# Performance work log

Measured on AMD Instinct MI355X. Metric: run time of the kernel, lower is better.

The kernel has to match this reference:

```python
import math
import jax, jax.numpy as jnp
from jax import lax
import numpy as np

D_MODEL = 1024
BATCH = 4
SEQ = 4096
DEPTH = 4

N_MIXERS = 2
N_NSA_LAYERS = (DEPTH + 1) // 2
N_DIFF_LAYERS = DEPTH // 2
HEAD_DIM = 64
ROPE_DIM = HEAD_DIM // 4
ROPE_THETA = 500000.0
NSA_HEADS = D_MODEL // HEAD_DIM
NSA_GROUPS = 4
NSA_HPG = NSA_HEADS // NSA_GROUPS
CMP_BLOCK = 32
CMP_STRIDE = 16
CMP_HIDDEN = 2 * HEAD_DIM
SEL_BLOCK = 64
SEL_TOPK = 16
WINDOW = 512
NSA_Q_CHUNK = 64
NSA_Q_W = NSA_HEADS * HEAD_DIM
NSA_KV_W = NSA_GROUPS * HEAD_DIM
NSA_IN = NSA_Q_W + 6 * NSA_KV_W + 3 * NSA_HEADS
DIFF_HEADS = D_MODEL // (2 * HEAD_DIM)
DIFF_V_DIM = 2 * HEAD_DIM
DIFF_W = DIFF_HEADS * 2 * HEAD_DIM
DIFF_IN = 3 * DIFF_W
ATT_BLOCK = 128
D_FF = 4 * D_MODEL
EPS = 1e-6
NEG_INF = -1e30
SEL_FORCE = 1e6


def rms_norm(x, g):
    xf = x.astype(jnp.float32)
    y = xf * lax.rsqrt(jnp.mean(xf * xf, axis=-1, keepdims=True) + EPS)
    return (y * g.astype(jnp.float32)).astype(x.dtype)


def rope_tables(positions):
    inv = ROPE_THETA ** (-jnp.arange(0, ROPE_DIM, 2, dtype=jnp.float32) / ROPE_DIM)
    ang = positions.astype(jnp.float32)[..., None] * inv
    return jnp.cos(ang), jnp.sin(ang)


def apply_partial_rope(x, cos, sin):
    half = ROPE_DIM // 2
    shape = cos.shape[:2] + (1,) * (x.ndim - 3) + cos.shape[-1:]
    c = cos.reshape(shape)
    s = sin.reshape(shape)
    x1 = x[..., :half].astype(jnp.float32)
    x2 = x[..., half:ROPE_DIM].astype(jnp.float32)
    rot = jnp.concatenate([x1 * c - x2 * s, x2 * c + x1 * s], axis=-1).astype(x.dtype)
    return jnp.concatenate([rot, x[..., ROPE_DIM:]], axis=-1)


def masked_softmax(s, mask):
    return jax.nn.softmax(jnp.where(mask, s, NEG_INF), axis=-1) * mask


def compress_blocks(blk, pe, w1, w2):
    B, NC = blk.shape[:2]
    z = (blk + pe[:, None, :]).transpose(0, 1, 3, 2, 4).reshape(B, NC, NSA_GROUPS, CMP_BLOCK * HEAD_DIM)
    return jax.nn.silu(z @ w1) @ w2


def nsa_mixer(h, cos, sin, w_in, b_gate, q_gain, k_gain, pe_k, w_ck1, w_ck2, pe_v, w_cv1, w_cv2, w_out):
    B, S, _ = h.shape
    G, HPG, dh = NSA_GROUPS, NSA_HPG, HEAD_DIM
    scale = 1.0 / math.sqrt(dh)
    sizes = [NSA_Q_W] + [NSA_KV_W] * 6 + [3 * NSA_HEADS]
    q, kc, vc, ks, vs, kw, vw, gl = jnp.split(h @ w_in, list(np.cumsum(sizes)[:-1]), axis=-1)
    q = rms_norm(q.reshape(B, S, NSA_HEADS, dh), q_gain)
    q_rot = apply_partial_rope(q, cos, sin)
    q_cmp = q.reshape(B, S, G, HPG, dh).transpose(0, 2, 3, 1, 4)
    q_rot = q_rot.reshape(B, S, G, HPG, dh).transpose(0, 2, 3, 1, 4)
    gates = jax.nn.sigmoid(gl.astype(jnp.float32) + b_gate.astype(jnp.float32)).reshape(B, S, NSA_HEADS, 3)

    n_cmp = (S - CMP_BLOCK) // CMP_STRIDE + 1
    idx = jnp.arange(n_cmp)[:, None] * CMP_STRIDE + jnp.arange(CMP_BLOCK)[None, :]
    kc = kc.reshape(B, S, G, dh)
    vc = vc.reshape(B, S, G, dh)
    k_cmp = rms_norm(compress_blocks(kc[:, idx], pe_k, w_ck1, w_ck2), k_gain[0]).transpose(0, 2, 1, 3)
    v_cmp = compress_blocks(vc[:, idx], pe_v, w_cv1, w_cv2).transpose(0, 2, 1, 3)
    cmp_start = jnp.arange(n_cmp) * CMP_STRIDE
    cmp_end = cmp_start + CMP_BLOCK - 1
    n_sel = S // SEL_BLOCK
    top_n = min(SEL_TOPK, n_sel)
    sel_start = jnp.arange(n_sel) * SEL_BLOCK
    overlap = ((cmp_start[:, None] <= sel_start[None, :] + SEL_BLOCK - 1)
               & (cmp_end[:, None] >= sel_start[None, :])).astype(jnp.float32)

    ks = apply_partial_rope(rms_norm(ks.reshape(B, S, G, dh), k_gain[1]), cos, sin)
    ks_blk = ks.transpose(0, 2, 1, 3).reshape(B, G, n_sel, SEL_BLOCK, dh)
    vs_blk = vs.reshape(B, S, G, dh).transpose(0, 2, 1, 3).reshape(B, G, n_sel, SEL_BLOCK, dh)
    kw = apply_partial_rope(rms_norm(kw.reshape(B, S, G, dh), k_gain[2]), cos, sin)
    pad = ((0, 0), (0, 0), (WINDOW, 0), (0, 0))
    kw_pad = jnp.pad(kw.transpose(0, 2, 1, 3), pad)
    vw_pad = jnp.pad(vw.reshape(B, S, G, dh).transpose(0, 2, 1, 3), pad)
    b_idx = jnp.arange(B)[:, None, None, None]
    g_idx = jnp.arange(G)[None, :, None, None]
    blk_ids = jnp.arange(n_sel)
    QC = NSA_Q_CHUNK

    def chunk(ci):
        s0 = ci * QC
        t = s0 + jnp.arange(QC)
        qc_ = lax.dynamic_slice_in_dim(q_cmp, s0, QC, axis=3)
        qr_ = lax.dynamic_slice_in_dim(q_rot, s0, QC, axis=3)
        sc = jnp.einsum('bghqd,bgcd->bghqc', qc_, k_cmp).astype(jnp.float32) * scale
        pc = masked_softmax(sc, cmp_end[None, :] <= t[:, None])
        o_cmp = jnp.einsum('bghqc,bgcd->bghqd', pc.astype(v_cmp.dtype), v_cmp)
        imp = jnp.einsum('bghqc,cs->bgqs', pc, overlap)
        bt = (t // SEL_BLOCK)[:, None]
        valid = blk_ids[None, :] <= bt
        forced = (blk_ids[None, :] == 0) | (blk_ids[None, :] == bt) | (blk_ids[None, :] == bt - 1)
        imp = jnp.where(forced, SEL_FORCE, jnp.where(valid, imp, -1.0))
        _, sel = lax.top_k(imp, top_n)
        kg = ks_blk[b_idx, g_idx, sel]
        vg = vs_blk[b_idx, g_idx, sel]
        ss = jnp.einsum('bghqd,bgqnld->bghqnl', qr_, kg).astype(jnp.float32) * scale
        tok = sel[..., None] * SEL_BLOCK + jnp.arange(SEL_BLOCK)
        ms = (tok <= t[:, None, None])[:, :, None]
        shp = ss.shape
        ps = masked_softmax(ss.reshape(shp[:4] + (top_n * SEL_BLOCK,)),
                            ms.reshape(ms.shape[:4] + (top_n * SEL_BLOCK,))).reshape(shp)
        o_sel = jnp.einsum('bghqnl,bgqnld->bghqd', ps.astype(vg.dtype), vg)
        kw_ = lax.dynamic_slice_in_dim(kw_pad, s0, WINDOW + QC, axis=2)
        vw_ = lax.dynamic_slice_in_dim(vw_pad, s0, WINDOW + QC, axis=2)
        kpos = s0 - WINDOW + jnp.arange(WINDOW + QC)
        mw = (kpos[None, :] <= t[:, None]) & (kpos[None, :] > t[:, None] - WINDOW) & (kpos[None, :] >= 0)
        sw = jnp.einsum('bghqd,bgkd->bghqk', qr_, kw_).astype(jnp.float32) * scale
        o_win = jnp.einsum('bghqk,bgkd->bghqd', masked_softmax(sw, mw).astype(vw_.dtype), vw_)
        g = lax.dynamic_slice_in_dim(gates, s0, QC, axis=1)
        g = g.reshape(B, QC, G, HPG, 3).transpose(0, 2, 3, 1, 4).astype(o_win.dtype)
        o = g[..., 0:1] * o_cmp + g[..., 1:2] * o_sel + g[..., 2:3] * o_win
        return o.transpose(0, 3, 1, 2, 4).reshape(B, QC, NSA_Q_W)

    outs = lax.map(chunk, jnp.arange(S // QC))
    return outs.transpose(1, 0, 2, 3).reshape(B, S, NSA_Q_W) @ w_out


def diff_mixer(h, cos, sin, layer_depth, w_in, q_gain, k_gain, lq1, lk1, lq2, lk2, subln_g, w_out):
    B, S, _ = h.shape
    dh = HEAD_DIM
    scale = 1.0 / math.sqrt(dh)
    q, k, v = jnp.split(h @ w_in, [DIFF_W, 2 * DIFF_W], axis=-1)
    q = apply_partial_rope(rms_norm(q.reshape(B, S, DIFF_HEADS, 2, dh), q_gain), cos, sin)
    k = apply_partial_rope(rms_norm(k.reshape(B, S, DIFF_HEADS, 2, dh), k_gain), cos, sin)
    q = q.transpose(0, 2, 3, 1, 4)
    k = k.transpose(0, 2, 3, 1, 4)
    v = v.reshape(B, S, DIFF_HEADS, DIFF_V_DIM).transpose(0, 2, 1, 3)
    lam_init = 0.8 - 0.6 * math.exp(-0.3 * (layer_depth - 1))
    lam = (jnp.exp(jnp.sum(lq1.astype(jnp.float32) * lk1.astype(jnp.float32)))
           - jnp.exp(jnp.sum(lq2.astype(jnp.float32) * lk2.astype(jnp.float32))) + lam_init)
    kpos = jnp.arange(S)

    def block(bi):
        s0 = bi * ATT_BLOCK
        qb = lax.dynamic_slice_in_dim(q, s0, ATT_BLOCK, axis=3)
        s = jnp.einsum('bhcqd,bhckd->bhcqk', qb, k).astype(jnp.float32) * scale
        t = s0 + jnp.arange(ATT_BLOCK)
        p = masked_softmax(s, kpos[None, :] <= t[:, None])
        a = p[:, :, 0] - lam * p[:, :, 1]
        o = jnp.einsum('bhqk,bhkd->bhqd', a.astype(v.dtype), v)
        o = rms_norm(o, subln_g) * (1.0 - lam_init)
        return o.transpose(0, 2, 1, 3).reshape(B, ATT_BLOCK, DIFF_W)

    outs = lax.map(block, jnp.arange(S // ATT_BLOCK))
    return outs.transpose(1, 0, 2, 3).reshape(B, S, DIFF_W) @ w_out


def setup_inputs(seed: int = 0) -> dict:
    key = jax.random.key(seed)
    ks = iter(jax.random.split(key, 32))
    D = D_MODEL

    def nrm(shape, scale):
        return jax.random.normal(next(ks), shape, jnp.float32) * scale

    def gain(shape):
        return 1.0 + nrm(shape, 0.02)

    x = nrm((BATCH, SEQ, D), 1.0)
    c = nrm((BATCH, D), 1.0)
    offsets = jax.random.randint(next(ks), (BATCH, 1), 0, 1024, dtype=jnp.int32)
    positions = (offsets + jnp.arange(SEQ, dtype=jnp.int32)[None, :]).astype(jnp.int32)
    NL, NDF = N_NSA_LAYERS, N_DIFF_LAYERS
    return {
        'x': x, 'c': c, 'positions': positions,
        'ln_mix_g': gain((DEPTH, D)), 'ln_mlp_g': gain((DEPTH, D)),
        'w_ada': nrm((DEPTH, D, 6 * D), D ** -0.5), 'b_ada': nrm((DEPTH, 6 * D), 0.01),
        'w_mlp_in': nrm((DEPTH, D, D_FF), D ** -0.5), 'w_mlp_out': nrm((DEPTH, D_FF, D), D_FF ** -0.5),
        'nsa_w_in': nrm((NL, D, NSA_IN), D ** -0.5), 'nsa_b_gate': nrm((NL, 3 * NSA_HEADS), 0.01),
        'nsa_q_gain': gain((NL, HEAD_DIM)), 'nsa_k_gain': gain((NL, 3, HEAD_DIM)),
        'nsa_pe_k': nrm((NL, CMP_BLOCK, HEAD_DIM), 0.1),
        'nsa_w_ck1': nrm((NL, CMP_BLOCK * HEAD_DIM, CMP_HIDDEN), (CMP_BLOCK * HEAD_DIM) ** -0.5),
        'nsa_w_ck2': nrm((NL, CMP_HIDDEN, HEAD_DIM), CMP_HIDDEN ** -0.5),
        'nsa_pe_v': nrm((NL, CMP_BLOCK, HEAD_DIM), 0.1),
        'nsa_w_cv1': nrm((NL, CMP_BLOCK * HEAD_DIM, CMP_HIDDEN), (CMP_BLOCK * HEAD_DIM) ** -0.5),
        'nsa_w_cv2': nrm((NL, CMP_HIDDEN, HEAD_DIM), CMP_HIDDEN ** -0.5),
        'nsa_w_out': nrm((NL, NSA_Q_W, D), NSA_Q_W ** -0.5),
        'diff_w_in': nrm((NDF, D, DIFF_IN), D ** -0.5),
        'diff_q_gain': gain((NDF, HEAD_DIM)), 'diff_k_gain': gain((NDF, HEAD_DIM)),
        'diff_lq1': nrm((NDF, HEAD_DIM), 0.1), 'diff_lk1': nrm((NDF, HEAD_DIM), 0.1),
        'diff_lq2': nrm((NDF, HEAD_DIM), 0.1), 'diff_lk2': nrm((NDF, HEAD_DIM), 0.1),
        'diff_subln_g': gain((NDF, DIFF_V_DIM)),
        'diff_w_out': nrm((NDF, DIFF_W, D), DIFF_W ** -0.5),
    }


def reference(x, c, positions, ln_mix_g, ln_mlp_g, w_ada, b_ada, w_mlp_in, w_mlp_out,
              nsa_w_in, nsa_b_gate, nsa_q_gain, nsa_k_gain, nsa_pe_k, nsa_w_ck1, nsa_w_ck2,
              nsa_pe_v, nsa_w_cv1, nsa_w_cv2, nsa_w_out,
              diff_w_in, diff_q_gain, diff_k_gain, diff_lq1, diff_lk1, diff_lq2, diff_lk2,
              diff_subln_g, diff_w_out):
# ... rest of the reference not shown
```

## Files before the change

kernel.hip:

```cpp
#include <hip/hip_runtime.h>
#include <hip/hip_cooperative_groups.h>
#include <hip/hip_bf16.h>
#include <cstdio>
#include <cstdint>
#include <cstring>
#include <utility>
namespace cg = cooperative_groups;

typedef unsigned short bf16_t;
typedef unsigned long long u64;

constexpr int D = 1024, NB = 4, S = 4096, T = NB * S, DFF = 4096;
constexpr int NSA_IN = 2608, NSA_P = 2816, DIFF_IN = 3072;
constexpr float EPS = 1e-6f;
constexpr float C2 = 0.125f * 1.4426950408889634f;
constexpr int NTHR = 512;
constexpr int LDS_BYTES = 147456;

constexpr size_t MiB = 1u << 20;
constexpr size_t WS_CTL = 0, CTL_ZERO_BYTES = 1 * MiB;
constexpr int CW_BAR = 4096;
constexpr int MISC_OFF = LDS_BYTES - 64;
constexpr size_t WS_MOD = 1 * MiB;
constexpr size_t WS_ROPE = 2 * MiB;
// ... 652 lines not shown
    const int jk = it >> 7, jj = jk >> 1, kv = jk & 1;
    transpose_item((kv ? P(nsa_w_cv1) : P(nsa_w_ck1)) + (size_t)jj * 2048 * 128, 2048, 128, 128, (bf16_t*)(P(ws) + WS_W1T) + (size_t)jk * 128 * 2048, scr, it & 127, lane);
  }
}
__device__ __forceinline__ void ph_cmp_bias(unsigned char* lds) {
  float* red = (float*)lds;
  const int tid = tid_(), n = tid & 127, ks = tid >> 7;
  for (int jk = bid_(); jk < 4; jk += gdim_()) {
    const int jj = jk >> 1, kv = jk & 1;
    const float* pe = (kv ? P(nsa_pe_v) : P(nsa_pe_k)) + jj * 2048; const float* w1 = (kv ? P(nsa_w_cv1) : P(nsa_w_ck1)) + (size_t)jj * 2048 * 128;
    float a = 0.f;
#pragma unroll 16
    for (int k = ks * 512; k < ks * 512 + 512; ++k) a += pe[k] * w1[(size_t)k * 128 + n];
    __syncthreads();
    red[ks * 128 + n] = a;
    __syncthreads();
    if (tid < 128) ((float*)(P(ws) + WS_SMALL))[64 + jk * 128 + tid] = red[tid] + red[128 + tid] + red[256 + tid] + red[384 + tid];
  }
}

__device__ __forceinline__ void ph_norm(const float* xin, const float* gvec, const float* mod  , int sh_off, int sc_off, bf16_t* H) {
  const int tid = tid_(), lane = tid & 63, wave = tid >> 6;
  for (int m = bid_() * 8 + wave; m < T; m += gdim_() * 8) {
    const int b = m >> 12;
    const float4* xr = (const float4*)(xin + (size_t)m * D) + lane;
    float4 v[4]; float ss = 0.f;
#pragma unroll
    for (int j = 0; j < 4; ++j) { v[j] = xr[64 * j]; ss += (v[j].x * v[j].x + v[j].y * v[j].y) + (v[j].z * v[j].z + v[j].w * v[j].w); }
    ss = wave_sum(ss);
    const float rstd = 1.0f / sqrtf(ss * (1.0f / D) + EPS);
#pragma unroll
    for (int j = 0; j < 4; ++j) {
      const int col = 4 * lane + 256 * j;
      const float4 g = *(const float4*)(gvec + col), sc = *(const float4*)(mod + (size_t)b * 6144 + sc_off + col), sh = *(const float4*)(mod + (size_t)b * 6144 + sh_off + col);
      const float h0 = v[j].x * rstd * g.x * (1.f + sc.x) + sh.x, h1 = v[j].y * rstd * g.y * (1.f + sc.y) + sh.y;
      const float h2 = v[j].z * rstd * g.z * (1.f + sc.z) + sh.z, h3 = v[j].w * rstd * g.w * (1.f + sc.w) + sh.w;
      uint2 o; o.x = pk2(h0, h1); o.y = pk2(h2, h3);
      *(uint2*)(H + (size_t)m * D + col) = o;
    }
  }
}

struct EpiStore { bf16_t* O; int ld; int relu2;
  __device__ __forceinline__ void operator()(int row, int col, const float* v) const {
    float a = v[0], b = v[1], c = v[2], d = v[3];
    if (relu2) { a = fmaxf(a, 0.f); a *= a; b = fmaxf(b, 0.f); b *= b; c = fmaxf(c, 0.f); c *= c; d = fmaxf(d, 0.f); d *= d; }
    uint2 o; o.x = pk2(a, b); o.y = pk2(c, d); *(uint2*)(O + (size_t)row * ld + col) = o; } };
struct EpiResid { const float* xin; float* xout; const float* gate;
  __device__ __forceinline__ void operator()(int row, int col, const float* v) const {
    const int b = row >> 12; const float4 g = *(const float4*)(gate + (size_t)b * 6144 + col); const float4 xi = *(const float4*)(xin + (size_t)row * D + col);
    float4 o; o.x = xi.x + g.x * v[0]; o.y = xi.y + g.y * v[1]; o.z = xi.z + g.z * v[2]; o.w = xi.w + g.w * v[3];
    *(float4*)(xout + (size_t)row * D + col) = o; } };

template <class Epi>
__device__ __forceinline__ void gemm_naive(const bf16_t* A, int lda, const float* W, int N, int K, unsigned char* lds, const Epi& E) {
  asm volatile("" : "+s"(N), "+s"(K), "+s"(lda));
  float* As = (float*)lds;
  float* Bs = As + 16 * 132;
  const int tid = tid_(), tx = tid & 31, ty = tid >> 5;
  const int nN = (N + 127) / 128, nM = T / 128;
  const int ar = tid >> 2, ak = (tid & 3) * 4, bk = tid >> 5, bc = (tid & 31) * 4;
  for (int u = bid_(); u < nM * nN; u += gdim_()) {
    const int pm = u / nN, pn = u % nN;
    float acc[8][4];
#pragma unroll
    for (int i = 0; i < 8; ++i) { acc[i][0] = 0.f; acc[i][1] = 0.f; acc[i][2] = 0.f; acc[i][3] = 0.f; }
    const bf16_t* Ap = A + (size_t)(pm * 128 + ar) * lda + ak;
    const int wcol = pn * 128 + bc; const bool bok = wcol < N;
    const float* Wp = W + (size_t)bk * N + (bok ? wcol : 0);
    for (int k0 = 0; k0 < K; k0 += 16) {
      const uint2 av = *(const uint2*)(Ap + k0);
      float4 bv = *(const float4*)(Wp + (size_t)k0 * N);
      if (!bok) bv = make_float4(0.f, 0.f, 0.f, 0.f);
      __syncthreads();
      As[(ak + 0) * 132 + ar] = bf2f(av.x & 0xffffu); As[(ak + 1) * 132 + ar] = bf2f(av.x >> 16);
      As[(ak + 2) * 132 + ar] = bf2f(av.y & 0xffffu); As[(ak + 3) * 132 + ar] = bf2f(av.y >> 16);
      *(float4*)(Bs + bk * 128 + bc) = bv;
      __syncthreads();
#pragma unroll
      for (int k = 0; k < 16; ++k) {
        const float4 a0 = *(const float4*)(As + k * 132 + ty * 8), a1 = *(const float4*)(As + k * 132 + ty * 8 + 4);
        const float4 b = *(const float4*)(Bs + k * 128 + tx * 4);
        const float a[8] = {a0.x, a0.y, a0.z, a0.w, a1.x, a1.y, a1.z, a1.w};
#pragma unroll
        for (int i = 0; i < 8; ++i) { acc[i][0] += a[i] * b.x; acc[i][1] += a[i] * b.y; acc[i][2] += a[i] * b.z; acc[i][3] += a[i] * b.w; }
      }
    }
    const int col = pn * 128 + tx * 4;
    if (col < N) {
#pragma unroll
      for (int i = 0; i < 8; ++i) E(pm * 128 + ty * 8 + i, col, acc[i]);
    }
  }
}

__device__ __forceinline__ void head_norm_rope(const float* v, const float* gain, const float* cs  , int sub, float* vn, float* vr) {
  float ss = 0.f;
#pragma unroll
  for (int i = 0; i < 8; ++i) ss += v[i] * v[i];
  ss += __shfl_xor(ss, 1); ss += __shfl_xor(ss, 2); ss += __shfl_xor(ss, 4);
  const float rstd = 1.0f / sqrtf(ss * (1.0f / 64.0f) + EPS);
#pragma unroll
  for (int i = 0; i < 8; ++i) vn[i] = v[i] * rstd * gain[sub * 8 + i];
#pragma unroll
  for (int i = 0; i < 8; ++i) {
    const float other = __shfl_xor(vn[i], 1);
    const float c = cs[i], s = cs[8 + i];
    float r = vn[i];
    if (sub == 0) r = vn[i] * c - other * s;
    else if (sub == 1) r = vn[i] * c + other * s;
    vr[i] = r;
  }
}

__device__ __forceinline__ void ph_post_diff(int j, bf16_t* PROJ) {
  const int tid = tid_(), lane = tid & 63, wave = tid >> 6, sub = lane & 7;
  const float* rope = (const float*)(P(ws) + WS_ROPE);
  for (int m = bid_() * 8 + wave; m < T; m += gdim_() * 8) {
    const float* cs = rope + (size_t)m * 16;
#pragma unroll
    for (int it = 0; it < 4; ++it) {
      bf16_t* ptr = PROJ + (size_t)m * DIFF_IN + it * 512 + lane * 8;
      float v[8], vn[8], vr[8]; unpack8(*(const uint4*)ptr, v);
      const float* gain = (it < 2) ? (P(diff_q_gain) + j * 64) : (P(diff_k_gain) + j * 64);
      head_norm_rope(v, gain, cs, sub, vn, vr);
      const float sc = (it < 2) ? C2 : 1.0f;
#pragma unroll
      for (int i = 0; i < 8; ++i) vr[i] *= sc;
      *(uint4*)ptr = pack8(vr);
    }
  }
}
__device__ __forceinline__ void ph_post_nsa(int j, bf16_t* PROJ, bf16_t* QC) {
  const int tid = tid_(), lane = tid & 63, wave = tid >> 6, sub = lane & 7;
  const float* rope = (const float*)(P(ws) + WS_ROPE);
  for (int m = bid_() * 8 + wave; m < T; m += gdim_() * 8) {
    const float* cs = rope + (size_t)m * 16;
#pragma unroll
    for (int it = 0; it < 2; ++it) {
      bf16_t* ptr = PROJ + (size_t)m * NSA_P + it * 512 + lane * 8;
      float v[8], vn[8], vr[8]; unpack8(*(const uint4*)ptr, v);
      head_norm_rope(v, P(nsa_q_gain) + j * 64, cs, sub, vn, vr);
#pragma unroll
      for (int i = 0; i < 8; ++i) { vr[i] *= C2; vn[i] *= C2; }
      *(uint4*)ptr = pack8(vr);
      *(uint4*)(QC + (size_t)m * D + it * 512 + lane * 8) = pack8(vn);
    }
    {
      const int hi = lane >> 5;
      bf16_t* ptr = PROJ + (size_t)m * NSA_P + (hi ? 2048 : 1536) + (lane & 31) * 8;
      float v[8], vn[8], vr[8]; unpack8(*(const uint4*)ptr, v);
      head_norm_rope(v, P(nsa_k_gain) + j * 192 + (hi ? 128 : 64), cs, sub, vn, vr);
      *(uint4*)ptr = pack8(vr);
    }
  }
}

template <int DV, int MODE>
__device__ __forceinline__ void attn_naive_unit(int b, int qc, const bf16_t* Qp, int ldq, const bf16_t* Kp, const bf16_t* Vp, int ldkv, bf16_t* Op, int ldo, const u64* selmask, unsigned char* lds) {
  constexpr int DVS = DV / 8;
  float* Ks = (float*)lds;
  float* Vs = Ks + 64 * 64;
  const int tid = tid_(), qi = tid & 63, sl = tid >> 6;
  const int qabs = qc * 64 + qi;
  const size_t rowq = (size_t)b * S + qabs;
  float q[64];
#pragma unroll
  for (int i = 0; i < 8; ++i) unpack8(*(const uint4*)(Qp + rowq * ldq + i * 8), q + i * 8);
  float m = -INFINITY, l = 0.f, o[DVS];
#pragma unroll
  for (int i = 0; i < DVS; ++i) o[i] = 0.f;
  u64 msk = 0ull; if (MODE == 1) msk = selmask[qabs];
  const int t_lo = (MODE == 2) ? (qc > 8 ? qc - 8 : 0) : 0;
  for (int tt = t_lo; tt <= qc; ++tt) {
    __syncthreads();
    { const int key = tid >> 3, ch = tid & 7; float f[8];
      unpack8(*(const uint4*)(Kp + ((size_t)b * S + tt * 64 + key) * ldkv + ch * 8), f);
#pragma unroll
      for (int i = 0; i < 8; ++i) Ks[key * 64 + ch * 8 + i] = f[i];
#pragma unroll
      for (int r = 0; r < DV / 64; ++r) {
        unpack8(*(const uint4*)(Vp + ((size_t)b * S + tt * 64 + key) * ldkv + r * 64 + ch * 8), f);
#pragma unroll
        for (int i = 0; i < 8; ++i) Vs[key * DV + r * 64 + ch * 8 + i] = f[i];
      } }
    __syncthreads();
    const bool tile_on = (MODE == 1) ? (((msk >> tt) & 1ull) != 0ull) : true;
    if (tile_on) {
      for (int jk = 0; jk < 64; ++jk) {
        const int key = tt * 64 + jk;
        bool valid = key <= qabs; if (MODE == 2) valid = valid && (key > qabs - 512);
        if (valid) {
          float s = 0.f;
#pragma unroll
          for (int d = 0; d < 64; d += 4) { const float4 kk = *(const float4*)(Ks + jk * 64 + d); s += q[d] * kk.x + q[d + 1] * kk.y + q[d + 2] * kk.z + q[d + 3] * kk.w; }
          const float mn = fmaxf(m, s); const float sc = exp2f(m - mn), pp = exp2f(s - mn);
          l = l * sc + pp;
#pragma unroll
          for (int i = 0; i < DVS; ++i) o[i] = o[i] * sc + pp * Vs[jk * DV + sl * DVS + i];
          m = mn;
        }
      }
    }
  }
  const float inv = l > 0.f ? 1.0f / l : 0.f;
  bf16_t* op = Op + rowq * ldo + sl * DVS;
  if (DVS == 8) { float r[8];
#pragma unroll
    for (int i = 0; i < 8; ++i) r[i] = o[i] * inv;
    *(uint4*)op = pack8(r);
  } else {
#pragma unroll
    for (int h2 = 0; h2 < DVS / 8; ++h2) { float r[8];
#pragma unroll
      for (int i = 0; i < 8; ++i) r[i] = o[h2 * 8 + i] * inv;
      *(uint4*)(op + h2 * 8) = pack8(r); }
  }
}

__device__ __forceinline__ void ph_attn_diff(unsigned char* lds) {
  const bf16_t* PROJ = (const bf16_t*)(P(ws) + WS_PROJ); bf16_t* ATT = (bf16_t*)(P(ws) + WS_ATT);
  const int NU = NB * 64 * 16;
  for (int u = bid_(); u < NU; u += gdim_()) {
    const int vh = u & 15, qc = 63 - ((u >> 4) & 63), b = u >> 10;
    const int h8 = vh >> 1, c = vh & 1;
    attn_naive_unit<128, 0>(b, qc, PROJ + vh * 64, DIFF_IN, PROJ + 1024 + vh * 64, PROJ + 2048 + h8 * 128, DIFF_IN, ATT + c * 1024 + h8 * 128, 2048, nullptr, lds);
  }
}
__device__ __forceinline__ void ph_attn_sel(unsigned char* lds) {
  const bf16_t* PROJ = (const bf16_t*)(P(ws) + WS_PROJ); bf16_t* OSEL = (bf16_t*)(P(ws) + WS_ATT + 32 * MiB);
  const u64* SEL = (const u64*)(P(ws) + WS_SEL);
  const int NU = NB * 64 * 16;
  for (int u = bid_(); u < NU; u += gdim_()) {
    const int hd = u & 15, qc = 63 - ((u >> 4) & 63), b = u >> 10, g = hd >> 2;
    attn_naive_unit<64, 1>(b, qc, PROJ + hd * 64, NSA_P, PROJ + 1536 + g * 64, PROJ + 1792 + g * 64, NSA_P, OSEL + hd * 64, D, SEL + (size_t)(b * 4 + g) * S, lds);
  }
}
__device__ __forceinline__ void ph_attn_win(unsigned char* lds) {
  const bf16_t* PROJ = (const bf16_t*)(P(ws) + WS_PROJ); bf16_t* OWIN = (bf16_t*)(P(ws) + WS_ATT + 64 * MiB);
  const int NU = NB * 64 * 16;
  for (int u = bid_(); u < NU; u += gdim_()) {
    const int hd = u & 15, qc = (u >> 4) & 63, b = u >> 10, g = hd >> 2;
    attn_naive_unit<64, 2>(b, qc, PROJ + hd * 64, NSA_P, PROJ + 2048 + g * 64, PROJ + 2304 + g * 64, NSA_P, OWIN + hd * 64, D, nullptr, lds);
  }
}

__device__ __forceinline__ void ph_compress(int j, unsigned char* lds) {
  typedef short bf16x8_t __attribute__((ext_vector_type(8))); typedef float f32x16_t __attribute__((ext_vector_type(16)));
  const bf16_t* PROJ = (const bf16_t*)(P(ws) + WS_PROJ);
  unsigned char* Xb = lds;
  float* part = (float*)(lds + 67584);
  float* hid = part + 2 * 32 * 128;
  const int tid = tid_(), lane = tid & 63, wave = tid >> 6, r = lane & 31, h = lane >> 5, nb = wave & 3, kh = wave >> 2;
  for (int it = bid_(); it < 256; it += gdim_()) {
    const int rt = it & 7, kv = (it >> 3) & 1, bg = it >> 4, b = bg >> 2, g = bg & 3;
    const bf16_t* W1T = (const bf16_t*)(P(ws) + WS_W1T) + (size_t)(j * 2 + kv) * 128 * 2048;
    const float* w2 = (kv ? P(nsa_w_cv2) : P(nsa_w_ck2)) + (size_t)j * 128 * 64;
    const int colbase = (kv ? 1280 : 1024) + g * 64;
    __syncthreads();
    for (int i = tid; i < 528 * 8; i += NTHR) { const int tk = i >> 3, ch = i & 7, tok = 512 * rt + tk;
      uint4 v = make_uint4(0u, 0u, 0u, 0u); if (tok < S) v = *(const uint4*)(PROJ + ((size_t)b * S + tok) * NSA_P + colbase + ch * 8);
      *(uint4*)(Xb + tk * 128 + ((ch ^ ((tk >> 4) & 7)) * 16)) = v; }
    __syncthreads();
    f32x16_t acc;
#pragma unroll
    for (int q = 0; q < 16; ++q) acc[q] = 0.f;
    const bf16_t* wrow = W1T + (size_t)(nb * 32 + r) * 2048 + 8 * h;
#pragma unroll 2
    for (int l = 16 * kh; l < 16 * kh + 16; ++l) {
      const int tk = 16 * r + l; const unsigned char* xr = Xb + tk * 128; const int sw = (tk >> 4) & 7;
#pragma unroll
      for (int dq = 0; dq < 4; ++dq) {
        const bf16x8_t av = *(const bf16x8_t*)(xr + (((2 * dq + h) ^ sw) * 16));
        const bf16x8_t bv = *(const bf16x8_t*)(wrow + l * 64 + 16 * dq);
        acc = __builtin_amdgcn_mfma_f32_32x32x16_bf16(av, bv, acc, 0, 0, 0);
      }
    }
#pragma unroll
    for (int q = 0; q < 16; ++q) part[(kh * 32 + ((q & 3) + 8 * (q >> 2) + 4 * h)) * 128 + nb * 32 + r] = acc[q];
    __syncthreads();
    const float* CB = (const float*)(P(ws) + WS_SMALL) + 64 + (j * 2 + kv) * 128;
    for (int i = tid; i < 32 * 128; i += NTHR) { const float hs = part[i] + part[4096 + i] + CB[i & 127]; hid[i] = hs / (1.f + expf(-hs)); }
    __syncthreads();
    { const int e = tid & 63, rq = tid >> 6; float o0 = 0.f, o1 = 0.f, o2 = 0.f, o3 = 0.f;
      for (int hh = 0; hh < 128; ++hh) { const float wv = w2[hh * 64 + e];
        o0 += hid[(rq * 4 + 0) * 128 + hh] * wv; o1 += hid[(rq * 4 + 1) * 128 + hh] * wv; o2 += hid[(rq * 4 + 2) * 128 + hh] * wv; o3 += hid[(rq * 4 + 3) * 128 + hh] * wv; }
      float ov[4] = {o0, o1, o2, o3};
      bf16_t* KC = (bf16_t*)(P(ws) + WS_KCMP);
      bf16_t* VT = (bf16_t*)(P(ws) + WS_VCMP);
#pragma unroll
      for (int rr = 0; rr < 4; ++rr) { const int c = 32 * rt + rq * 4 + rr; float v = ov[rr];
        if (kv == 0) { const float ss = wave_sum(v * v); v = v * (1.0f / sqrtf(ss * (1.0f / 64.0f) + EPS)) * P(nsa_k_gain)[j * 192 + e]; }
        if (c >= 255) v = 0.f;
        if (kv == 0) KC[((size_t)bg * 256 + c) * 64 + e] = (bf16_t)f2bf(v); else VT[((size_t)bg * 64 + e) * 256 + c] = (bf16_t)f2bf(v); }
    }
  }
}

__device__ __forceinline__ void ph_cmp_attn(unsigned char* lds) {
  typedef short bf16x8_t __attribute__((ext_vector_type(8))); typedef float f32x16_t __attribute__((ext_vector_type(16)));
  unsigned char* Kimg = lds;
  unsigned char* VTl = lds + 32768;
  float* IMP = (float*)(lds + 32768 + 33280);
  unsigned* selb = (unsigned*)(IMP + 64 * 64);
  const bf16_t* QC = (const bf16_t*)(P(ws) + WS_OC);
  const bf16_t* KC = (const bf16_t*)(P(ws) + WS_KCMP); const bf16_t* VT = (const bf16_t*)(P(ws) + WS_VCMP);
  bf16_t* OCMP = (bf16_t*)(P(ws) + WS_ATT);
  u64* SEL = (u64*)(P(ws) + WS_SEL);
  const int tid = tid_(), lane = tid & 63, wave = tid >> 6, r32 = lane & 31, hi = lane >> 5, hh = wave >> 1, qh = wave & 1;
  const int G = gdim_(), bx = bid_(); const int v0 = (G % 8 == 0) ? (bx % 8) * (G / 8) + bx / 8 : bx;
  for (int vcu = v0; vcu < 256; vcu += G) {
    const int bg = vcu >> 4, b = bg >> 2, g = bg & 3;
    __syncthreads();
    for (int i = tid; i < 2048; i += NTHR) { const int c = i >> 3, ch = i & 7; *(uint4*)(Kimg + ch * 4096 + c * 16) = *(const uint4*)(KC + ((size_t)bg * 256 + c) * 64 + ch * 8); }
    for (int i = tid; i < 4096; i += NTHR) { const int d = i >> 6, c8 = i & 63; *(uint2*)(VTl + d * 520 + c8 * 8) = *(const uint2*)(VT + ((size_t)bg * 64 + d) * 256 + c8 * 4); }
#pragma unroll 1
    for (int ui = 0; ui < 4; ++ui) {
      const int qc = (vcu & 15) + 16 * ui, t0 = qc * 64;
      __syncthreads();
      for (int i = tid; i < 64 * 64; i += NTHR) IMP[i] = 0.f;
      if (tid < 128) selb[tid] = 0u;
      const int t = t0 + 32 * qh + r32;
      bf16x8_t qr[4];
      { const bf16_t* qp = QC + ((size_t)b * S + t) * D + (g * 4 + hh) * 64 + hi * 8;
#pragma unroll
        for (int d0 = 0; d0 < 4; ++d0) qr[d0] = *(const bf16x8_t*)(qp + d0 * 16); }
      __syncthreads();
      const int nc = 4 * qc + 2 * qh + 1, nct = (nc + 31) >> 5;
#define CMP_TILE(PACC, ct) do { \
        _Pragma("unroll") for (int q = 0; q < 16; ++q) PACC[q] = 0.f; \
        _Pragma("unroll") for (int d0 = 0; d0 < 4; ++d0) { const bf16x8_t kf = *(const bf16x8_t*)(Kimg + (2 * d0 + hi) * 4096 + (32 * (ct) + r32) * 16); PACC = __builtin_amdgcn_mfma_f32_32x32x16_bf16(kf, qr[d0], PACC, 0, 0, 0); } \
        _Pragma("unroll") for (int q = 0; q < 16; ++q) { const int c = 32 * (ct) + (q & 3) + 8 * (q >> 2) + 4 * hi; const bool ok = (16 * c + 31 <= t) && (c < 255); PACC[q] = ok ? PACC[q] : -INFINITY; } } while (0)
      float mx = -INFINITY;
#pragma unroll 1
      for (int ct = 0; ct < nct; ++ct) { f32x16_t pacc; CMP_TILE(pacc, ct);
#pragma unroll
        for (int q = 0; q < 16; ++q) mx = fmaxf(mx, pacc[q]); }
      mx = fmaxf(mx, __shfl_xor(mx, 32));
      const float ms = (mx == -INFINITY) ? 0.f : mx;
      float sum = 0.f;
#pragma unroll 1
      for (int ct = 0; ct < nct; ++ct) { f32x16_t pacc; CMP_TILE(pacc, ct);
#pragma unroll
        for (int q = 0; q < 16; ++q) sum += exp2f(pacc[q] - ms); }
      sum += __shfl_xor(sum, 32);
      const float inv = sum > 0.f ? 1.0f / sum : 0.f;
      f32x16_t o0, o1;
#pragma unroll
      for (int q = 0; q < 16; ++q) { o0[q] = 0.f; o1[q] = 0.f; }
      float* improw = IMP + (32 * qh + r32) * 64;
#pragma unroll 1
      for (int ct = 0; ct < nct; ++ct) {
        f32x16_t pr; CMP_TILE(pr, ct);
#pragma unroll
        for (int q = 0; q < 16; ++q) pr[q] = exp2f(pr[q] - ms) * inv;
#pragma unroll
        for (int g4 = 0; g4 < 4; ++g4) { const int mi = 8 * ct + 2 * g4 + hi; const float last = pr[4 * g4 + 3];
          atomicAdd(improw + mi, (pr[4 * g4] + pr[4 * g4 + 1]) + (pr[4 * g4 + 2] + last));
          if (mi + 1 < 64) atomicAdd(improw + mi + 1, last); }
#pragma unroll
        for (int s2 = 0; s2 < 2; ++s2) {
          uint4 pw; pw.x = pg8::cvt_pk_bf16(pr[8 * s2 + 0], pr[8 * s2 + 1]); pw.y = pg8::cvt_pk_bf16(pr[8 * s2 + 2], pr[8 * s2 + 3]);
          pw.z = pg8::cvt_pk_bf16(pr[8 * s2 + 4], pr[8 * s2 + 5]); pw.w = pg8::cvt_pk_bf16(pr[8 * s2 + 6], pr[8 * s2 + 7]);
          const bf16x8_t pa = __builtin_bit_cast(bf16x8_t, pw);
          const int cb = (32 * ct + 16 * s2 + 4 * hi) * 2;
          { const uint2 lo = *(const uint2*)(VTl + r32 * 520 + cb), hi2 = *(const uint2*)(VTl + r32 * 520 + cb + 16);
            uint4 vv; vv.x = lo.x; vv.y = lo.y; vv.z = hi2.x; vv.w = hi2.y; o0 = __builtin_amdgcn_mfma_f32_32x32x16_bf16(pa, __builtin_bit_cast(bf16x8_t, vv), o0, 0, 0, 0); }
          { const uint2 lo = *(const uint2*)(VTl + (32 + r32) * 520 + cb), hi2 = *(const uint2*)(VTl + (32 + r32) * 520 + cb + 16);
            uint4 vv; vv.x = lo.x; vv.y = lo.y; vv.z = hi2.x; vv.w = hi2.y; o1 = __builtin_amdgcn_mfma_f32_32x32x16_bf16(pa, __builtin_bit_cast(bf16x8_t, vv), o1, 0, 0, 0); }
        }
      }
#undef CMP_TILE
      { bf16_t* op = OCMP + ((size_t)b * S + t0 + 32 * qh) * D + (g * 4 + hh) * 64 + r32;
#pragma unroll
        for (int q = 0; q < 16; ++q) { const int row = (q & 3) + 8 * (q >> 2) + 4 * hi; op[(size_t)row * D] = (bf16_t)f2bf(o0[q]); op[(size_t)row * D + 32] = (bf16_t)f2bf(o1[q]); } }
      __syncthreads();
      const int qi = tid >> 3, sub = tid & 7, tq = t0 + qi, bt = tq >> 6;
      float vals[8];
#pragma unroll
      for (int k = 0; k < 8; ++k) { const int sb = sub + 8 * k; const float v = IMP[qi * 64 + sb];
        const bool forced = (sb == 0) || (sb == bt) || (sb == bt - 1), valid = sb <= bt; vals[k] = forced ? 1e6f : (valid ? v : -1.0f); }
      __syncthreads();
#pragma unroll
      for (int k = 0; k < 8; ++k) IMP[qi * 64 + sub + 8 * k] = vals[k];
      __syncthreads();
      int cnt[8];
#pragma unroll
      for (int k = 0; k < 8; ++k) cnt[k] = 0;
      for (int s2 = 0; s2 < 64; ++s2) { const float w = IMP[qi * 64 + s2];
#pragma unroll
        for (int k = 0; k < 8; ++k) cnt[k] += (w > vals[k] || (w == vals[k] && s2 < sub + 8 * k)) ? 1 : 0; }
      unsigned lo = 0u, hi32 = 0u;
#pragma unroll
      for (int k = 0; k < 8; ++k) if (cnt[k] < 16) { const int sb = sub + 8 * k; if (sb < 32) lo |= 1u << sb; else hi32 |= 1u << (sb - 32); }
      if (lo) atomicOr(&selb[qi * 2], lo);
      if (hi32) atomicOr(&selb[qi * 2 + 1], hi32);
      __syncthreads();
      if (tid < 64) SEL[(size_t)bg * S + t0 + tid] = (u64)selb[tid * 2] | ((u64)selb[tid * 2 + 1] << 32);
    }
  }
}

__device__ __forceinline__ void ph_combine_nsa(int j) {
  const bf16_t* PROJ = (const bf16_t*)(P(ws) + WS_PROJ);
  const bf16_t* OCMP = (const bf16_t*)(P(ws) + WS_ATT); const bf16_t* OSEL = OCMP + (size_t)T * D; const bf16_t* OWIN = OSEL + (size_t)T * D;
  bf16_t* OC = (bf16_t*)(P(ws) + WS_OC);
  for (size_t i = (size_t)bid_() * NTHR + tid_(); i < (size_t)T * 128; i += (size_t)gdim_() * NTHR) {
    const size_t m = i >> 7; const int cg8 = (int)(i & 127), hd = cg8 >> 3;
    float gt[3];
#pragma unroll
    for (int r = 0; r < 3; ++r) { const float gl = bf2f(PROJ[m * NSA_P + 2560 + hd * 3 + r]) + P(nsa_b_gate)[j * 48 + hd * 3 + r]; gt[r] = 1.0f / (1.0f + expf(-gl)); }
    float a[8], bb[8], cc[8], o[8];
    unpack8(*(const uint4*)(OCMP + m * D + cg8 * 8), a); unpack8(*(const uint4*)(OSEL + m * D + cg8 * 8), bb); unpack8(*(const uint4*)(OWIN + m * D + cg8 * 8), cc);
#pragma unroll
    for (int k = 0; k < 8; ++k) o[k] = gt[0] * a[k] + gt[1] * bb[k] + gt[2] * cc[k];
    *(uint4*)(OC + m * D + cg8 * 8) = pack8(o);
  }
}
__device__ __forceinline__ void ph_combine_diff(int j) {
  const bf16_t* ATT = (const bf16_t*)(P(ws) + WS_ATT); bf16_t* OC = (bf16_t*)(P(ws) + WS_OC);
  const float lam = ((const float*)(P(ws) + WS_SMALL))[j]; const float osc = 1.0f - lam_init_of(j);
  const int tid = tid_(), lane = tid & 63, wave = tid >> 6;
  for (int m = bid_() * 8 + wave; m < T; m += gdim_() * 8) {
#pragma unroll
    for (int it = 0; it < 2; ++it) {
      const int col = it * 512 + lane * 8;
      float a[8], b2[8], o[8]; unpack8(*(const uint4*)(ATT + (size_t)m * 2048 + col), a); unpack8(*(const uint4*)(ATT + (size_t)m * 2048 + 1024 + col), b2);
      float ss = 0.f;
#pragma unroll
      for (int k = 0; k < 8; ++k) { o[k] = a[k] - lam * b2[k]; ss += o[k] * o[k]; }
      ss += __shfl_xor(ss, 1); ss += __shfl_xor(ss, 2); ss += __shfl_xor(ss, 4); ss += __shfl_xor(ss, 8);
      const float rstd = 1.0f / sqrtf(ss * (1.0f / 128.0f) + EPS);
#pragma unroll
      for (int k = 0; k < 8; ++k) o[k] = o[k] * rstd * P(diff_subln_g)[j * 128 + (col & 127) + k] * osc;
      *(uint4*)(OC + (size_t)m * D + col) = pack8(o);
    }
  }
}

constexpr int N_PHASES = 1 + 4 * 10;
template <int PH> __device__ __forceinline__ void run_phase(unsigned char* lds, int lo, int hi, const XcdBarrier& bar) {
  if (PH < lo || PH >= hi) return;
  bool did = true;
  if constexpr (PH == 0) { ph_prologue(lds); __syncthreads(); ph_cmp_bias(lds); __syncthreads(); ph_weights(lds); }
  else {
    constexpr int i = (PH - 1) / 10, lp = (PH - 1) % 10, j = i >> 1; constexpr bool nsa = (i & 1) == 0;
    float* MOD = (float*)(P(ws) + WS_MOD);
    bf16_t* H = (bf16_t*)(P(ws) + WS_H); bf16_t* PROJ = (bf16_t*)(P(ws) + WS_PROJ); bf16_t* OC = (bf16_t*)(P(ws) + WS_OC); bf16_t* HID = (bf16_t*)(P(ws) + WS_HID);
    const float* mod = MOD + (size_t)i * 4 * 6144;
    const float* xcur = (i == 0 && lp < 7) ? P(x) : P(out);
    if constexpr (lp == 0) ph_norm(xcur, P(ln_mix_g) + i * D, mod, 0, 1024, H);
    const bf16_t* WTL = (const bf16_t*)(P(ws) + WS_WT + (size_t)i * WT_LAYER);
    PG8_LAS unsigned char* l3 = (PG8_LAS unsigned char*)lds;
    if constexpr (lp == 1) {
      constexpr int N = nsa ? NSA_P : DIFF_IN;
      pg8::Gemm g{H, WTL, T, N, D}; pg8::StaticOrder S; S.init(T, N, gdim_(), bid_());
      pg8::EpiBf16<0> E{PROJ, N};
      pg8::gemm_phase<pg8::EpiBf16<0>, pg8::StaticOrder, true, true>(l3, g, S, E);
    }
    if constexpr (lp == 2) { if constexpr (nsa) { ph_post_nsa(j, PROJ, OC); ph_compress(j, lds); } else ph_post_diff(j, PROJ); }
    if constexpr (lp == 3) { if constexpr (nsa) { ph_cmp_attn(lds); __syncthreads(); ph_attn_win_fast(lds); } else ph_attn_diff_fast(lds); }
    if constexpr (lp == 4) { if constexpr (nsa) ph_attn_sel_fast(lds); else did = false; }
    if constexpr (lp == 5) { if constexpr (nsa) ph_combine_nsa(j); else ph_combine_diff(j); }
    if constexpr (lp == 6) {
      pg8::Gemm g{OC, WTL + WT_OUT / 2, T, D, D}; pg8::StaticOrder S; S.init(T, D, gdim_(), bid_());
      pg8::EpiResid E{xcur, P(out), mod + 2048};
      pg8::gemm_phase<pg8::EpiResid, pg8::StaticOrder, true, true>(l3, g, S, E);
    }
    if constexpr (lp == 7) ph_norm(P(out), P(ln_mlp_g) + i * D, mod, 3072, 4096, H);
    if constexpr (lp == 8) {
      pg8::Gemm g{H, WTL + WT_MI / 2, T, DFF, D}; pg8::StaticOrder S; S.init(T, DFF, gdim_(), bid_());
      pg8::EpiBf16<2> E{HID, DFF};
      pg8::gemm_phase<pg8::EpiBf16<2>, pg8::StaticOrder, true, true>(l3, g, S, E);
    }
    if constexpr (lp == 9) {
      pg8::Gemm g{HID, WTL + WT_MO / 2, T, D, DFF}; pg8::StaticOrder S; S.init(T, D, gdim_(), bid_());
      pg8::EpiResid E{P(out), P(out), mod + 5120};
      pg8::gemm_phase<pg8::EpiResid, pg8::StaticOrder, true, true>(l3, g, S, E);
    }
  }
  if (did && PH + 1 < hi) { if (PH == 0) cg::this_grid().sync(); else xcd_barrier(bar); }
}
template <int... I> __device__ __forceinline__ void run_all(std::integer_sequence<int, I...>, unsigned char* lds, int lo, int hi, const XcdBarrier& bar) { (run_phase<I>(lds, lo, hi, bar), ...); }
__global__ void __launch_bounds__(NTHR) fwd_kernel(Params p) {
  extern __shared__ __attribute__((aligned(16))) unsigned char lds[];
  volatile __attribute__((address_space(3))) unsigned* misc = (volatile __attribute__((address_space(3))) unsigned*)((__attribute__((address_space(3))) unsigned char*)lds + MISC_OFF);
  if (tid_() < 16) misc[tid_()] = 0u;
  __syncthreads();
  const XcdBarrier bar = xcd_barrier_post((unsigned*)(P(ws) + WS_CTL) + CW_BAR, misc);
  run_all(std::make_integer_sequence<int, N_PHASES>{}, lds, p.ph_lo, p.ph_hi, bar);
}

extern "C" void kernel_launch(void* const* d_in, const int* in_sizes, int n_in, void* d_out, int out_size, void* d_ws, size_t ws_size, hipStream_t stream) {
  static int grid = 0;
  if (grid == 0) {
    if (n_in != 29 || out_size != T * D || ws_size < WS_END) { fprintf(stderr, "kernel_launch: unexpected problem (n_in %d, out %d, ws %zu)\n", n_in, out_size, ws_size); grid = -1; return; }
    int dev = 0, cus = 0, per_cu = 0;
    hipGetDevice(&dev); hipDeviceGetAttribute(&cus, hipDeviceAttributeMultiprocessorCount, dev);
    hipFuncSetAttribute((const void*)fwd_kernel, hipFuncAttributeMaxDynamicSharedMemorySize, LDS_BYTES);
    hipOccupancyMaxActiveBlocksPerMultiprocessor(&per_cu, (const void*)fwd_kernel, NTHR, LDS_BYTES);
    if (per_cu < 1) { fprintf(stderr, "kernel_launch: occupancy query says %d blocks/CU\n", per_cu); per_cu = 1; }
    grid = cus * 1;
    (void)hipGetLastError();
  }
  if (grid < 0) return;
  if (hipMemsetAsync((char*)d_ws + WS_CTL, 0, CTL_ZERO_BYTES, stream) != hipSuccess) { fprintf(stderr, "kernel_launch: memset failed\n"); return; }
  Params p{};
  memcpy((void*)&p, (const void*)d_in, 29 * sizeof(void*));
  p.out = (float*)d_out; p.ws = (unsigned char*)d_ws; p.ph_lo = 0; p.ph_hi = N_PHASES;
  void* args[] = {&p};
  hipError_t e = hipLaunchCooperativeKernel((const void*)fwd_kernel, dim3(grid), dim3(NTHR), args, LDS_BYTES, stream);
  if (e != hipSuccess) fprintf(stderr, "cooperative launch failed: %s (grid %d)\n", hipGetErrorString(e), grid);
}
```

Baseline: 4.307 ms.

## Use online softmax, radix-select top-k, and skip masking for full tiles in compressed attention

The compressed-attention phase now computes max and sum in a single online-softmax pass over score tiles instead of two, which removes one full recomputation of the QK MFMA tiles. Causal masking is skipped for tiles that lie fully inside the causal limit, and the exp2 calls use the hardware intrinsic. The per-query top-16 block selection, an O(64²) count-based rank over LDS, is replaced by a wave-level radix select on order-preserving keys using ballots, with tie-breaking folded into the keys. The importance rows are padded to stride 65 to avoid LDS bank conflicts. A phase-repeat mask, defaulting to zero, adds optional phase re-execution for timing probes.

```diff
diff --git a/kernel.hip b/kernel.hip
--- a/kernel.hip
+++ b/kernel.hip
@@ -978,7 +978,6 @@
   unsigned char* Kimg = lds;
   unsigned char* VTl = lds + 32768;
   float* IMP = (float*)(lds + 32768 + 33280);
-  unsigned* selb = (unsigned*)(IMP + 64 * 64);
   const bf16_t* QC = (const bf16_t*)(P(ws) + WS_OC);
   const bf16_t* KC = (const bf16_t*)(P(ws) + WS_KCMP); const bf16_t* VT = (const bf16_t*)(P(ws) + WS_VCMP);
   bf16_t* OCMP = (bf16_t*)(P(ws) + WS_ATT);
@@ -994,8 +993,7 @@
     for (int ui = 0; ui < 4; ++ui) {
       const int qc = (vcu & 15) + 16 * ui, t0 = qc * 64;
       __syncthreads();
-      for (int i = tid; i < 64 * 64; i += NTHR) IMP[i] = 0.f;
-      if (tid < 128) selb[tid] = 0u;
+      for (int i = tid; i < 64 * 65; i += NTHR) IMP[i] = 0.f;
       const int t = t0 + 32 * qh + r32;
       bf16x8_t qr[4];
       { const bf16_t* qp = QC + ((size_t)b * S + t) * D + (g * 4 + hh) * 64 + hi * 8;
@@ -1003,33 +1001,37 @@
         for (int d0 = 0; d0 < 4; ++d0) qr[d0] = *(const bf16x8_t*)(qp + d0 * 16); }
       __syncthreads();
       const int nc = 4 * qc + 2 * qh + 1, nct = (nc + 31) >> 5;
+      int climit = (t - 31) >> 4; if (climit > 254) climit = 254;
+      const int cfull = (t0 + 32 * qh - 31) >> 4;
 #define CMP_TILE(PACC, ct) do { \
         _Pragma("unroll") for (int q = 0; q < 16; ++q) PACC[q] = 0.f; \
         _Pragma("unroll") for (int d0 = 0; d0 < 4; ++d0) { const bf16x8_t kf = *(const bf16x8_t*)(Kimg + (2 * d0 + hi) * 4096 + (32 * (ct) + r32) * 16); PACC = __builtin_amdgcn_mfma_f32_32x32x16_bf16(kf, qr[d0], PACC, 0, 0, 0); } \
-        _Pragma("unroll") for (int q = 0; q < 16; ++q) { const int c = 32 * (ct) + (q & 3) + 8 * (q >> 2) + 4 * hi; const bool ok = (16 * c + 31 <= t) && (c < 255); PACC[q] = ok ? PACC[q] : -INFINITY; } } while (0)
-      float mx = -INFINITY;
+        if (32 * (ct) + 31 > cfull) { const int rel = climit - 32 * (ct) - 4 * hi; \
+          _Pragma("unroll") for (int q = 0; q < 16; ++q) PACC[q] = (((q & 3) + 8 * (q >> 2)) <= rel) ? PACC[q] : -INFINITY; } } while (0)
+      float mx = -INFINITY, sum = 0.f;
 #pragma unroll 1
       for (int ct = 0; ct < nct; ++ct) { f32x16_t pacc; CMP_TILE(pacc, ct);
-#pragma unroll
-        for (int q = 0; q < 16; ++q) mx = fmaxf(mx, pacc[q]); }
-      mx = fmaxf(mx, __shfl_xor(mx, 32));
-      const float ms = (mx == -INFINITY) ? 0.f : mx;
-      float sum = 0.f;
-#pragma unroll 1
-      for (int ct = 0; ct < nct; ++ct) { f32x16_t pacc; CMP_TILE(pacc, ct);
-#pragma unroll
-        for (int q = 0; q < 16; ++q) sum += exp2f(pacc[q] - ms); }
-      sum += __shfl_xor(sum, 32);
+        float tm = pacc[0];
+#pragma unroll
+        for (int q = 1; q < 16; ++q) tm = fmaxf(tm, pacc[q]);
+        const float mn = fmaxf(mx, tm), mns = (mn == -INFINITY) ? 0.f : mn;
+        float ts = 0.f;
+#pragma unroll
+        for (int q = 0; q < 16; ++q) ts += __builtin_amdgcn_exp2f(pacc[q] - mns);
+        sum = sum * __builtin_amdgcn_exp2f(mx - mns) + ts; mx = mn; }
+      { const float mo = __shfl_xor(mx, 32), so = __shfl_xor(sum, 32); const float M = fmaxf(mx, mo), Ms = (M == -INFINITY) ? 0.f : M;
+        sum = sum * __builtin_amdgcn_exp2f(mx - Ms) + so * __builtin_amdgcn_exp2f(mo - Ms); mx = Ms; }
+      const float ms = mx;
       const float inv = sum > 0.f ? 1.0f / sum : 0.f;
       f32x16_t o0, o1;
 #pragma unroll
       for (int q = 0; q < 16; ++q) { o0[q] = 0.f; o1[q] = 0.f; }
-      float* improw = IMP + (32 * qh + r32) * 64;
+      float* improw = IMP + (32 * qh + r32) * 65;
 #pragma unroll 1
       for (int ct = 0; ct < nct; ++ct) {
         f32x16_t pr; CMP_TILE(pr, ct);
 #pragma unroll
-        for (int q = 0; q < 16; ++q) pr[q] = exp2f(pr[q] - ms) * inv;
+        for (int q = 0; q < 16; ++q) pr[q] = __builtin_amdgcn_exp2f(pr[q] - ms) * inv;
 #pragma unroll
         for (int g4 = 0; g4 < 4; ++g4) { const int mi = 8 * ct + 2 * g4 + hi; const float last = pr[4 * g4 + 3];
           atomicAdd(improw + mi, (pr[4 * g4] + pr[4 * g4 + 1]) + (pr[4 * g4 + 2] + last));
@@ -1051,28 +1053,21 @@
 #pragma unroll
         for (int q = 0; q < 16; ++q) { const int row = (q & 3) + 8 * (q >> 2) + 4 * hi; op[(size_t)row * D] = (bf16_t)f2bf(o0[q]); op[(size_t)row * D + 32] = (bf16_t)f2bf(o1[q]); } }
       __syncthreads();
-      const int qi = tid >> 3, sub = tid & 7, tq = t0 + qi, bt = tq >> 6;
-      float vals[8];
-#pragma unroll
-      for (int k = 0; k < 8; ++k) { const int sb = sub + 8 * k; const float v = IMP[qi * 64 + sb];
-        const bool forced = (sb == 0) || (sb == bt) || (sb == bt - 1), valid = sb <= bt; vals[k] = forced ? 1e6f : (valid ? v : -1.0f); }
-      __syncthreads();
-#pragma unroll
-      for (int k = 0; k < 8; ++k) IMP[qi * 64 + sub + 8 * k] = vals[k];
-      __syncthreads();
-      int cnt[8];
-#pragma unroll
-      for (int k = 0; k < 8; ++k) cnt[k] = 0;
-      for (int s2 = 0; s2 < 64; ++s2) { const float w = IMP[qi * 64 + s2];
-#pragma unroll
-        for (int k = 0; k < 8; ++k) cnt[k] += (w > vals[k] || (w == vals[k] && s2 < sub + 8 * k)) ? 1 : 0; }
-      unsigned lo = 0u, hi32 = 0u;
-#pragma unroll
-      for (int k = 0; k < 8; ++k) if (cnt[k] < 16) { const int sb = sub + 8 * k; if (sb < 32) lo |= 1u << sb; else hi32 |= 1u << (sb - 32); }
-      if (lo) atomicOr(&selb[qi * 2], lo);
-      if (hi32) atomicOr(&selb[qi * 2 + 1], hi32);
-      __syncthreads();
-      if (tid < 64) SEL[(size_t)bg * S + t0 + tid] = (u64)selb[tid * 2] | ((u64)selb[tid * 2 + 1] << 32);
+#pragma unroll 1
+      for (int k8 = 0; k8 < 8; ++k8) {
+        const int qi = wave * 8 + k8, tq = t0 + qi, bt = tq >> 6, sb = lane;
+        const float v = IMP[qi * 65 + sb];
+        const bool forced = (sb == 0) || (sb == bt) || (sb == bt - 1), valid = sb <= bt;
+        const float vv = forced ? (1e6f + (float)(64 - sb)) : (valid ? v : (-1.0f - (float)sb));
+        const unsigned bits = __float_as_uint(vv); const unsigned key = (bits & 0x80000000u) ? ~bits : (bits | 0x80000000u);
+        unsigned prefix = 0u;
+#pragma unroll 1
+        for (int bit = 31; bit >= 0; --bit) { const unsigned cand = prefix | (1u << bit); const int cnt = __popcll(__ballot(key >= cand)); if (cnt >= 16) prefix = cand; }
+        const u64 gt = __ballot(key > prefix); u64 eq = __ballot(key == prefix);
+        int need = 16 - __popcll(gt); u64 m = gt;
+        while (need > 0 && eq != 0ull) { const u64 low = eq & (0ull - eq); m |= low; eq ^= low; --need; }
+        if (lane == 0) SEL[(size_t)bg * S + tq] = m;
+      }
     }
   }
 }
@@ -1115,8 +1110,8 @@
 }
 
 constexpr int N_PHASES = 1 + 4 * 10;
-template <int PH> __device__ __forceinline__ void run_phase(unsigned char* lds, int lo, int hi, const XcdBarrier& bar) {
-  if (PH < lo || PH >= hi) return;
+constexpr unsigned long long REPEAT_MASK = 0ull;
+template <int PH> __device__ __forceinline__ bool phase_body(unsigned char* lds) {
   bool did = true;
   if constexpr (PH == 0) { ph_prologue(lds); __syncthreads(); ph_cmp_bias(lds); __syncthreads(); ph_weights(lds); }
   else {
@@ -1155,6 +1150,12 @@
       pg8::gemm_phase<pg8::EpiResid, pg8::StaticOrder, true, true>(l3, g, S, E);
     }
   }
+  return did;
+}
+template <int PH> __device__ __forceinline__ void run_phase(unsigned char* lds, int lo, int hi, const XcdBarrier& bar) {
+  if (PH < lo || PH >= hi) return;
+  const bool did = phase_body<PH>(lds);
+  if constexpr (((REPEAT_MASK >> PH) & 1ull) != 0ull) { if (did) { if (PH == 0) cg::this_grid().sync(); else xcd_barrier(bar); phase_body<PH>(lds); } }
   if (did && PH + 1 < hi) { if (PH == 0) cg::this_grid().sync(); else xcd_barrier(bar); }
 }
 template <int... I> __device__ __forceinline__ void run_all(std::integer_sequence<int, I...>, unsigned char* lds, int lo, int hi, const XcdBarrier& bar) { (run_phase<I>(lds, lo, hi, bar), ...); }
```

Measured after the change: 4.182 ms. 1.03x faster.
